# Kernel optimization log

Hardware: AMD Instinct MI355X
Metric: run time of the kernel (lower is better)

The kernel has to match this reference:

```python
import math
import jax, jax.numpy as jnp
from jax import lax

D_MODEL = 1024
BATCH = 8
SEQ = 8192
DEPTH = 2

D_FF = 2816
N_EVEN = (DEPTH + 1) // 2
N_ODD = DEPTH // 2
S5_WIDTH = D_MODEL // 2
S5_GROUP = 16
S5_GROUPS = S5_WIDTH // S5_GROUP
S5_STATE = 64
GLA_HEADS = 4
GLA_DK = D_MODEL // 4 // GLA_HEADS
GLA_DV = D_MODEL // 2 // GLA_HEADS
GLA_RANK = 16
GLA_GATE_NORM = 16.0
RET_HEADS = 8
RET_DK = D_MODEL // RET_HEADS
RET_DV = 2 * D_MODEL // RET_HEADS
ROPE_BASE = 10000.0
CHUNK = 64
EPS = 1e-6

AB_IN = S5_WIDTH + 2 * GLA_HEADS * GLA_DK + 2 * GLA_HEADS * GLA_DV + 2 * GLA_RANK
AB_OUT = S5_WIDTH + GLA_HEADS * GLA_DV
RET_IN = 2 * RET_HEADS * RET_DK + 2 * RET_HEADS * RET_DV
RET_OUT = RET_HEADS * RET_DV


def rmsnorm(x, g):
    xf = x.astype(jnp.float32)
    y = xf * lax.rsqrt(jnp.mean(xf * xf, axis=-1, keepdims=True) + EPS)
    return (y * g.astype(jnp.float32)).astype(x.dtype)


def head_rmsnorm(o, g):
    y = o * lax.rsqrt(jnp.mean(o * o, axis=-1, keepdims=True) + EPS)
    return y * g.astype(jnp.float32).reshape(o.shape[-2], o.shape[-1])


def swiglu_ffn(h, w1, w2):
    gate, up = jnp.split(h @ w1, 2, axis=-1)
    return (jax.nn.silu(gate) * up) @ w2


def to_heads(t, n_heads):
    b, l, _ = t.shape
    return t.reshape(b, l, n_heads, -1).transpose(0, 2, 1, 3)


def flip_seq(t):
    return jnp.flip(t, axis=2)


def _complex_affine_combine(e1, e2):
    a1r, a1i, b1r, b1i = e1
    a2r, a2i, b2r, b2i = e2
    return (a2r * a1r - a2i * a1i,
            a2r * a1i + a2i * a1r,
            a2r * b1r - a2i * b1i + b2r,
            a2r * b1i + a2i * b1r + b2i)


def s5_bidirectional(u, lam_re, lam_im, b_re, b_im, c_re, c_im, log_dt, d_skip):
    f32 = jnp.float32
    uf = u.astype(f32)
    seq_len = u.shape[1]
    y = uf * d_skip.astype(f32).reshape(S5_GROUPS, S5_GROUP)
    for direction in range(2):
        lr = jnp.minimum(lam_re[direction].astype(f32), -1e-4)
        li = lam_im[direction].astype(f32)
        dt = jnp.exp(log_dt[direction].astype(f32))[:, None]
        mag = jnp.exp(lr * dt)
        ar = mag * jnp.cos(li * dt)
        ai = mag * jnp.sin(li * dt)
        den = lr * lr + li * li
        cr = ((ar - 1.0) * lr + ai * li) / den
        ci = (ai * lr - (ar - 1.0) * li) / den
        br = b_re[direction].astype(f32)
        bi = b_im[direction].astype(f32)
        bbr = cr[..., None] * br - ci[..., None] * bi
        bbi = cr[..., None] * bi + ci[..., None] * br
        bu_r = jnp.einsum('blgp,gnp->blgn', uf, bbr)
        bu_i = jnp.einsum('blgp,gnp->blgn', uf, bbi)
        a_r = jnp.broadcast_to(ar[None, None], (1, seq_len) + ar.shape)
        a_i = jnp.broadcast_to(ai[None, None], (1, seq_len) + ai.shape)
        _, _, xr, xi = lax.associative_scan(_complex_affine_combine, (a_r, a_i, bu_r, bu_i),
                                            reverse=(direction == 1), axis=1)
        y = y + jnp.einsum('blgn,gpn->blgp', xr, c_re[direction].astype(f32)) \
              - jnp.einsum('blgn,gpn->blgp', xi, c_im[direction].astype(f32))
    return y


def gla_chunked(q, k, v, g, strict):
    b_, h_, l_, dk = q.shape
    dv = v.shape[-1]
    n = l_ // CHUNK
    q = q.reshape(b_, h_, n, CHUNK, dk)
    k = k.reshape(b_, h_, n, CHUNK, dk)
    v = v.reshape(b_, h_, n, CHUNK, dv)
    g = g.reshape(b_, h_, n, CHUNK, dk)
    cum = jnp.cumsum(g, axis=3)
    q_dec = q * jnp.exp(cum)
    k_inv = k * jnp.exp(-cum)
    mask = jnp.tril(jnp.ones((CHUNK, CHUNK), dtype=bool), k=-1 if strict else 0)
    scores = jnp.where(mask, jnp.einsum('bhnid,bhnjd->bhnij', q_dec, k_inv), 0.0)
    o_intra = jnp.einsum('bhnij,bhnjv->bhniv', scores, v)
    last = cum[:, :, :, -1:, :]
    kv = jnp.einsum('bhnjd,bhnjv->bhndv', k * jnp.exp(last - cum), v)
    chunk_decay = jnp.exp(last[:, :, :, 0, :])

    def step(state, inp):
        dec, kv_c = inp
        return dec[..., None] * state + kv_c, state

    _, s_before = lax.scan(step, jnp.zeros((b_, h_, dk, dv), jnp.float32),
                           (jnp.moveaxis(chunk_decay, 2, 0), jnp.moveaxis(kv, 2, 0)))
    s_before = jnp.moveaxis(s_before, 0, 2)
    o_inter = jnp.einsum('bhnid,bhndv->bhniv', q_dec, s_before)
    return (o_intra + o_inter).reshape(b_, h_, l_, dv)


def retention_chunkwise(q, k, v, log_gamma, strict):
    b_, h_, l_, dk = q.shape
    dv = v.shape[-1]
    n = l_ // CHUNK
    q = q.reshape(b_, h_, n, CHUNK, dk)
    k = k.reshape(b_, h_, n, CHUNK, dk)
    v = v.reshape(b_, h_, n, CHUNK, dv)
    idx_i = jnp.arange(CHUNK)
    diff_i = idx_i[:, None] - idx_i[None, :]
    mask = diff_i >= (1 if strict else 0)
    idx = idx_i.astype(jnp.float32)
    diff = jnp.maximum(diff_i, 0).astype(jnp.float32)
    decay_mat = jnp.where(mask[None], jnp.exp(diff[None] * log_gamma[:, None, None]), 0.0)
    scores = jnp.einsum('bhnid,bhnjd->bhnij', q, k) * decay_mat[None, :, None]
    o_intra = jnp.einsum('bhnij,bhnjv->bhniv', scores, v)
    zeta = jnp.exp((CHUNK - 1.0 - idx)[None, :] * log_gamma[:, None])
    xi = jnp.exp((idx + 1.0)[None, :] * log_gamma[:, None])
    kv = jnp.einsum('bhnjd,bhnjv,hj->bhndv', k, v, zeta)
    chunk_decay = jnp.exp(CHUNK * log_gamma)

    def step(state, kv_c):
        return chunk_decay[None, :, None, None] * state + kv_c, state

    _, r_before = lax.scan(step, jnp.zeros((b_, h_, dk, dv), jnp.float32), jnp.moveaxis(kv, 2, 0))
    r_before = jnp.moveaxis(r_before, 0, 2)
    o_inter = jnp.einsum('bhnid,bhndv,hi->bhniv', q, r_before, xi)
    return (o_intra + o_inter).reshape(b_, h_, l_, dv)


def rotary(t):
    dk = t.shape[-1]
    half = dk // 2
    pos = jnp.arange(t.shape[2], dtype=jnp.float32)
    inv = jnp.exp(-math.log(ROPE_BASE) * jnp.arange(half, dtype=jnp.float32) / half)
    ang = pos[:, None] * inv[None, :]
    cos, sin = jnp.cos(ang), jnp.sin(ang)
    t1, t2 = t[..., :half], t[..., half:]
    return jnp.concatenate([t1 * cos - t2 * sin, t1 * sin + t2 * cos], axis=-1)


def s5_gla_mixer(h, w_in, lam_re, lam_im, b_re, b_im, c_re, c_im, log_dt, d_skip, w_glu,
                 w_gk, b_gk, gla_norm, w_out):
    b_, l_, _ = h.shape
    hk = GLA_HEADS * GLA_DK
    hv = GLA_HEADS * GLA_DV
    proj = h @ w_in
    cuts = [S5_WIDTH, S5_WIDTH + hk, S5_WIDTH + 2 * hk, S5_WIDTH + 2 * hk + hv, S5_WIDTH + 2 * hk + 2 * hv]
    u, q, k, v, og, glo = jnp.split(proj, cuts, axis=-1)
    y = s5_bidirectional(u.reshape(b_, l_, S5_GROUPS, S5_GROUP), lam_re, lam_im, b_re, b_im,
                         c_re, c_im, log_dt, d_skip).reshape(b_, l_, S5_WIDTH)
    gy = jax.nn.gelu(y).astype(h.dtype)
    s5_out = gy * jax.nn.sigmoid(gy @ w_glu)
    glo = glo.reshape(b_, l_, 2, GLA_RANK)
    gk = jnp.einsum('blsr,srk->blsk', glo, w_gk) + b_gk
    gk = jax.nn.log_sigmoid(gk.astype(jnp.float32)) / GLA_GATE_NORM
    qh = to_heads(q, GLA_HEADS).astype(jnp.float32) * GLA_DK ** -0.5
    kh = to_heads(k, GLA_HEADS).astype(jnp.float32)
    vh = to_heads(v, GLA_HEADS).astype(jnp.float32)
    gf = to_heads(gk[:, :, 0], GLA_HEADS)
    gb = to_heads(gk[:, :, 1], GLA_HEADS)
    o_f = gla_chunked(qh, kh, vh, gf, strict=False)
    o_b = flip_seq(gla_chunked(flip_seq(qh), flip_seq(kh), flip_seq(vh), flip_seq(gb), strict=True))
    o = head_rmsnorm((o_f + o_b).transpose(0, 2, 1, 3), gla_norm).reshape(b_, l_, hv)
    gla_out = o.astype(h.dtype) * jax.nn.silu(og)
    return jnp.concatenate([s5_out, gla_out], axis=-1) @ w_out


def retention_mixer(h, w_in, ret_norm, w_out):
    b_, l_, _ = h.shape
    hk = RET_HEADS * RET_DK
    hv = RET_HEADS * RET_DV
    q, k, v, og = jnp.split(h @ w_in, [hk, 2 * hk, 2 * hk + hv], axis=-1)
    qh = rotary(to_heads(q, RET_HEADS).astype(jnp.float32))
    kh = rotary(to_heads(k, RET_HEADS).astype(jnp.float32)) * RET_DK ** -0.5
    vh = to_heads(v, RET_HEADS).astype(jnp.float32)
    lg_f = jnp.log1p(-jnp.exp2(-5.0 - jnp.arange(RET_HEADS, dtype=jnp.float32)))
    lg_b = lg_f[::-1]
    o_f = retention_chunkwise(qh, kh, vh, lg_f, strict=False)
    o_b = flip_seq(retention_chunkwise(flip_seq(qh), flip_seq(kh), flip_seq(vh), lg_b, strict=True))
    o = head_rmsnorm((o_f + o_b).transpose(0, 2, 1, 3), ret_norm).reshape(b_, l_, hv)
    return (o.astype(h.dtype) * jax.nn.silu(og)) @ w_out


def setup_inputs(seed: int = 0) -> dict:
    key = jax.random.key(seed)
    ks = jax.random.split(key, 32)
    f32 = jnp.float32

    def nrm(k, shape, scale):
        return jax.random.normal(k, shape, f32) * scale

    def gain(k, shape):
        return 1.0 + 0.02 * jax.random.normal(k, shape, f32)

    n_idx = jnp.arange(S5_STATE, dtype=f32)
    return {
        'x': nrm(ks[0], (BATCH, SEQ, D_MODEL), 1.0),
        'ffn1_norm': gain(ks[1], (DEPTH, D_MODEL)),
        'ffn1_w1': nrm(ks[2], (DEPTH, D_MODEL, 2 * D_FF), D_MODEL ** -0.5),
        'ffn1_w2': nrm(ks[3], (DEPTH, D_FF, D_MODEL), D_FF ** -0.5),
        'mix_norm': gain(ks[4], (DEPTH, D_MODEL)),
        'ffn2_norm': gain(ks[5], (DEPTH, D_MODEL)),
        'ffn2_w1': nrm(ks[6], (DEPTH, D_MODEL, 2 * D_FF), D_MODEL ** -0.5),
        'ffn2_w2': nrm(ks[7], (DEPTH, D_FF, D_MODEL), D_FF ** -0.5),
        'ab_w_in': nrm(ks[8], (N_EVEN, D_MODEL, AB_IN), D_MODEL ** -0.5),
        's5_lambda_re': -0.5 + 0.01 * jax.random.normal(ks[9], (N_EVEN, 2, S5_GROUPS, S5_STATE), f32),
        's5_lambda_im': math.pi * n_idx + 0.01 * jax.random.normal(ks[10], (N_EVEN, 2, S5_GROUPS, S5_STATE), f32),
        's5_b_re': nrm(ks[11], (N_EVEN, 2, S5_GROUPS, S5_STATE, S5_GROUP), (2 * S5_GROUP) ** -0.5),
        's5_b_im': nrm(ks[12], (N_EVEN, 2, S5_GROUPS, S5_STATE, S5_GROUP), (2 * S5_GROUP) ** -0.5),
        's5_c_re': nrm(ks[13], (N_EVEN, 2, S5_GROUPS, S5_GROUP, S5_STATE), (2 * S5_STATE) ** -0.5),
        's5_c_im': nrm(ks[14], (N_EVEN, 2, S5_GROUPS, S5_GROUP, S5_STATE), (2 * S5_STATE) ** -0.5),
        's5_log_dt': jax.random.uniform(ks[15], (N_EVEN, 2, S5_GROUPS), f32, math.log(1e-3), math.log(1e-1)),
        's5_d': nrm(ks[16], (N_EVEN, S5_WIDTH), 1.0),
        's5_w_glu': nrm(ks[17], (N_EVEN, S5_WIDTH, S5_WIDTH), S5_WIDTH ** -0.5),
        'gla_w_gk': nrm(ks[18], (N_EVEN, 2, GLA_RANK, GLA_HEADS * GLA_DK), GLA_RANK ** -0.5),
        'gla_b_gk': nrm(ks[19], (N_EVEN, 2, GLA_HEADS * GLA_DK), 0.1),
        'gla_norm': gain(ks[20], (N_EVEN, GLA_HEADS * GLA_DV)),
        'ab_w_out': nrm(ks[21], (N_EVEN, AB_OUT, D_MODEL), AB_OUT ** -0.5),
        'ret_w_in': nrm(ks[22], (N_ODD, D_MODEL, RET_IN), D_MODEL ** -0.5),
        'ret_norm': gain(ks[23], (N_ODD, RET_OUT)),
# ... rest of the reference not shown
```

## Files before the change

kernel.hip:

```cpp
#include <hip/hip_runtime.h>
#include <hip/hip_cooperative_groups.h>
#include <cstdio>
#include <cstdint>
namespace cg = cooperative_groups;

#ifndef ONE_LAUNCH
#define ONE_LAUNCH 1
#endif

#ifndef PHASE_MASK
#define PHASE_MASK 0xffffffffffull
#endif
#define EN(n) (((PHASE_MASK) >> (n)) & 1ull)
#ifndef PROBE_MASK
#define PROBE_MASK 0ull
#endif
#define LAS __attribute__((address_space(3)))
typedef unsigned short bf16_t;
typedef short bf16x8 __attribute__((ext_vector_type(8)));
typedef float f32x4 __attribute__((ext_vector_type(4)));
typedef float f32x2 __attribute__((ext_vector_type(2)));
typedef unsigned u32x2 __attribute__((ext_vector_type(2)));
typedef unsigned u32x4 __attribute__((ext_vector_type(4)));
__device__ __forceinline__ u32x4 mk4(unsigned a, unsigned b, unsigned c, unsigned d) { return (u32x4){a, b, c, d}; }
__device__ __forceinline__ u32x2 mk2(unsigned a, unsigned b) { return (u32x2){a, b}; }
__device__ __forceinline__ f32x2 mkf2(float a, float b) { return (f32x2){a, b}; }

constexpr int NTHR = 512;
constexpr int LDS_BYTES = 147456;
constexpr int NPHASE = 32;

struct Params { const float* in[26]; float* out; unsigned char* ws; };
typedef const __attribute__((address_space(4))) Params* CP;

constexpr size_t MiB = 1ull << 20;
constexpr size_t OFF_W1 = 0, SZ_W1 = 11 * MiB;
constexpr size_t OFF_W2 = 44 * MiB, SZ_W2 = 5 * MiB + MiB / 2;
constexpr size_t OFF_WIN0 = 66 * MiB;
constexpr size_t OFF_WGLU = 70 * MiB + MiB / 2;
constexpr size_t OFF_WOUT0 = 71 * MiB;
constexpr size_t OFF_WIN1 = 73 * MiB;
constexpr size_t OFF_WOUT1 = 85 * MiB;
constexpr size_t OFF_ROPE = 89 * MiB;
constexpr size_t OFF_KTAB = 93 * MiB;
constexpr size_t OFF_S5P = 97 * MiB;
constexpr size_t OFF_XN = 98 * MiB;
constexpr size_t OFF_R = 226 * MiB;
constexpr size_t OFF_ACT = OFF_R;
constexpr size_t OFF_PQ = OFF_R;
constexpr size_t OFF_AS5 = OFF_R + 224 * MiB;
constexpr size_t OFF_E = OFF_R + 304 * MiB;
constexpr size_t OFF_KG = OFF_R + 352 * MiB;
constexpr size_t OFF_H = OFF_R + 432 * MiB;
constexpr size_t OFF_GST = OFF_R + 448 * MiB;
constexpr size_t OFF_GDEC = OFF_R + 704 * MiB;
constexpr size_t OFF_GY = OFF_R + 706 * MiB;
constexpr size_t OFF_PROJ1 = OFF_R;
constexpr size_t OFF_RST = OFF_R + 384 * MiB;
constexpr size_t OFF_SSQ = 998 * MiB;
constexpr int SSN = 65536 * 16;
constexpr size_t OFF_XB2 = OFF_R + 448 * MiB;
constexpr size_t OFF_OBUF = OFF_R + 640 * MiB;

__device__ __forceinline__ int otid() { int t = threadIdx.x; asm volatile("" : "+v"(t)); return t; }
__device__ __forceinline__ int obid() { int t = blockIdx.x; asm volatile("" : "+s"(t)); return t; }
__device__ __forceinline__ bf16_t f2bf(float f) { unsigned u = __float_as_uint(f); u += 0x7FFFu + ((u >> 16) & 1u); return (bf16_t)(u >> 16); }
__device__ __forceinline__ float bf2f(unsigned b) { return __uint_as_float(b << 16); }
typedef __bf16 bf16x2_t __attribute__((ext_vector_type(2)));
typedef float f32x2_t __attribute__((ext_vector_type(2)));
__device__ __forceinline__ unsigned pack2(float lo, float hi) { const f32x2_t v = {lo, hi}; const bf16x2_t b = __builtin_convertvector(v, bf16x2_t); return __builtin_bit_cast(unsigned, b); }
__device__ __forceinline__ float bflo(unsigned w) { return __uint_as_float(w << 16); }
__device__ __forceinline__ float bfhi(unsigned w) { return __uint_as_float(w & 0xffff0000u); }
__device__ __forceinline__ float fast_sigmoid(float x) { return __builtin_amdgcn_rcpf(1.0f + __expf(-x)); }
__device__ __forceinline__ float silu_f(float x) { return x * fast_sigmoid(x); }
__device__ __forceinline__ float gelu_tanh(float x) { const float u = 0.7978845608028654f * (x + 0.044715f * x * x * x); return x * fast_sigmoid(2.0f * u); }

namespace pg8 {
constexpr int BM = 256, BK = 64, HALF = 128, HTB = HALF * BK * 2, STAGE_BYTES = 8 * HTB, NXCD = 8, WGM = 8;
__device__ __forceinline__ int lds_byte(int r, int c) { const int st = (r >> 4) * 2 + (c >> 5), rr = r & 15, cc = c & 31, ob = rr * 64 + cc * 2; return st * 1024 + (ob ^ (((ob >> 9) & 1) << 5)); }
__device__ __forceinline__ void stage_rc(int b, int& R, int& C) { const int st = b / 1024, sb = b % 1024, swz = sb ^ (((sb >> 9) & 1) << 5); R = (st >> 1) * 16 + swz / 64; C = (st & 1) * 32 + (swz % 64) / 2; }

__device__ __forceinline__ int perm32(int rho) { const int n = rho >> 4, i = rho & 15; return 8 * (i >> 2) + 4 * n + (i & 3); }
struct Unit { int pm, pn, bz; };
struct Gemm { const bf16_t* A; const bf16_t* Bt; int lda, ldb, K, nM, nN, nB; size_t strideA, strideB; };

struct Sched {
    int nM, nN, nwg, total, G, c;
    __device__ void init(int nM_, int nN_, int nB_, int G_, int c_) { nM = nM_; nN = nN_; nwg = nM * nN; total = nwg * nB_; G = G_; c = c_; }
    __device__ bool next(int i, Unit& u) const {
        const long L = (long)i * G + c; if (L >= total) return false;
        u.bz = (int)(L / nwg); int wgid = (int)(L % nwg);
        { const int q = nwg / NXCD, r = nwg % NXCD, xcd = wgid % NXCD, off = wgid / NXCD; wgid = (xcd < r ? xcd * (q + 1) : r * (q + 1) + (xcd - r) * q) + off; }
        const int nig = WGM * nN, gid = wgid / nig, fm = gid * WGM, gsz = (nM - fm) < WGM ? (nM - fm) : WGM;
        u.pm = fm + ((wgid % nig) % gsz); u.pn = (wgid % nig) / gsz; return true;
    }
};

template <class Epi>
__device__ __forceinline__ void gemm_phase(LAS unsigned char* lds, const Gemm g, const Epi& E) {
    const int tid = otid(), wid = __builtin_amdgcn_readfirstlane(tid >> 6), lane = tid & 63, wr = wid >> 2, wc = wid & 3, fr = lane & 15, fq = lane >> 4;
    const int nt = g.K / BK;
    Sched S; S.init(g.nM, g.nN, g.nB, (int)gridDim.x, obid());
    unsigned voffA[2], voffB[2];
#pragma unroll
    for (int i = 0; i < 2; ++i) { int R, C; stage_rc(tid * 16 + i * 8192, R, C); const int Rb = Epi::PERM ? ((R & ~31) + perm32(R & 31)) : R;
        voffA[i] = (unsigned)(R * g.lda + C) * 2u; voffB[i] = (unsigned)(Rb * g.ldb + C) * 2u; }
    const size_t kstep = (size_t)(BK * 2);
    const size_t hstepA = (size_t)HALF * g.lda * 2, hstepB = (size_t)HALF * g.ldb * 2;
    const size_t tstepA = 2 * hstepA, tstepB = 2 * hstepB;
    const unsigned ldsw = (unsigned)wid * 1024u;
    const int aoff = lds_byte(wr * 64 + fr, fq * 8), boff = lds_byte(wc * 32 + fr, fq * 8);
#define PG8_SA(b, h) (((b) * 2 + (h)) * HTB)
#define PG8_SB(b, h) ((4 + (b) * 2 + (h)) * HTB)
#define PG8_STAGE(bufoff, gbase, voff) do { _Pragma("unroll") for (int _i = 0; _i < 2; ++_i) \
        __builtin_amdgcn_global_load_lds((const unsigned*)((const char*)(gbase) + (voff)[_i]), (LAS unsigned*)(lds + (bufoff) + ldsw + _i * 8192), 16, 0, 0); } while (0)
#define PG8_LDA(dst, b, h) do { _Pragma("unroll") for (int m = 0; m < 4; ++m) _Pragma("unroll") for (int k = 0; k < 2; ++k) dst[m][k] = *(const LAS bf16x8*)(lds + PG8_SA(b, h) + aoff + m * 2048 + k * 1024); } while (0)
#define PG8_LDB(dst, b, h) do { _Pragma("unroll") for (int n = 0; n < 2; ++n) _Pragma("unroll") for (int k = 0; k < 2; ++k) dst[n][k] = *(const LAS bf16x8*)(lds + PG8_SB(b, h) + boff + n * 2048 + k * 1024); } while (0)
#define PG8_MMA(ai, bj, At, Bt) do { __builtin_amdgcn_s_setprio(1); _Pragma("unroll") for (int m = 0; m < 4; ++m) _Pragma("unroll") for (int n = 0; n < 2; ++n) _Pragma("unroll") for (int k = 0; k < 2; ++k) \
        acc[ai][bj][m][n] = __builtin_amdgcn_mfma_f32_16x16x32_bf16(Bt[n][k], At[m][k], acc[ai][bj][m][n], 0, 0, 0); __builtin_amdgcn_s_setprio(0); } while (0)
#define PG8_WAIT_V(n) asm volatile("s_waitcnt vmcnt(" #n ")" ::: "memory")
#define PG8_WAIT_L(n) asm volatile("s_waitcnt lgkmcnt(" #n ")" ::: "memory")
#define PG8_BAR __builtin_amdgcn_s_barrier()
#define PG8_SCHED __builtin_amdgcn_sched_barrier(0)
    Unit cur, nxt; int ui = 0;
    if (!S.next(0, cur)) return;
    int tag0 = -1, tag1 = -1, tag2 = -1, tag3 = -1; LAS float* rstab = (LAS float*)(lds + STAGE_BYTES);
    if constexpr (Epi::RSTD) {
        { Unit t_; for (int i = 0; S.next(i, t_); ++i) { const int pm = t_.pm; if (pm == tag0 || pm == tag1 || pm == tag2 || pm == tag3) continue;
                if (tag0 < 0) tag0 = pm; else if (tag1 < 0) tag1 = pm; else if (tag2 < 0) tag2 = pm; else tag3 = pm; } }
#pragma unroll
        for (int sl = 0; sl < 2; ++sl) { const int slot = (tid >> 8) + 2 * sl; const int pm = slot == 0 ? tag0 : slot == 1 ? tag1 : slot == 2 ? tag2 : tag3;
            if (pm >= 0) { const f32x4* p = (const f32x4*)(E.SS + ((size_t)pm * 256 + (tid & 255)) * 16); const f32x4 a = p[0], b = p[1], c = p[2], d = p[3]; const f32x4 t = (a + b) + (c + d);
                rstab[slot * 256 + (tid & 255)] = rsqrtf(((t[0] + t[1]) + (t[2] + t[3])) * (1.0f / 1024.0f) + 1e-6f); } }
        __syncthreads();
    }
    f32x4 acc[2][2][4][2];
#pragma unroll
    for (int a = 0; a < 2; ++a)
#pragma unroll
        for (int b = 0; b < 2; ++b)
#pragma unroll
            for (int m = 0; m < 4; ++m)
#pragma unroll
                for (int n = 0; n < 2; ++n) acc[a][b][m][n] = (f32x4){0.f, 0.f, 0.f, 0.f};
// ... 502 lines not shown
    float v = -0.0317486983145803f;
    v = h == 1 ? -0.015748356968139168f : v; v = h == 2 ? -0.007843177461025893f : v; v = h == 3 ? -0.003913899321136329f : v; v = h == 4 ? -0.0019550348358033506f : v;
    v = h == 5 ? -0.0009770396478266127f : v; v = h == 6 ? -0.0004884004981088745f : v; v = h == 7 ? -0.0002441704321739145f : v; return v;
}

struct KRaw { uint4 a, b; f32x4 c0, c1, s0, s1; };
__device__ __forceinline__ KRaw rot_load(const bf16_t* rowp, const float* cs, const float* sn, int dq) {
    KRaw k; k.a = *(const uint4*)(rowp + dq); k.b = *(const uint4*)(rowp + 64 + dq);
    k.c0 = *(const f32x4*)(cs + dq); k.c1 = *(const f32x4*)(cs + dq + 4); k.s0 = *(const f32x4*)(sn + dq); k.s1 = *(const f32x4*)(sn + dq + 4); return k;
}
__device__ __forceinline__ void rot_apply(const KRaw& k, float (&r1)[8], float (&r2)[8]) {
    const unsigned aw[4] = {k.a.x, k.a.y, k.a.z, k.a.w}, bw[4] = {k.b.x, k.b.y, k.b.z, k.b.w};
#pragma unroll
    for (int i = 0; i < 8; ++i) { const float t1 = (i & 1) ? bfhi(aw[i >> 1]) : bflo(aw[i >> 1]), t2 = (i & 1) ? bfhi(bw[i >> 1]) : bflo(bw[i >> 1]);
        const float cv = i < 4 ? k.c0[i & 3] : k.c1[i & 3], sv = i < 4 ? k.s0[i & 3] : k.s1[i & 3]; r1[i] = t1 * cv - t2 * sv; r2[i] = t1 * sv + t2 * cv; }
}
__device__ __forceinline__ void load_rot(const bf16_t* rowp, const float* cs, const float* sn, int dq, float (&r1)[8], float (&r2)[8]) { const KRaw k = rot_load(rowp, cs, sn, dq); rot_apply(k, r1, r2); }

__device__ void ret_a_unit(CP P, int hf, int unit, LAS unsigned char* lds) {
    const int vh = (unit >> 3) & 1, ur = (unit & 7) | ((unit >> 4) << 3), sc = ur & 31, h = (ur >> 5) & 7, bl = ur >> 8;
    const bf16_t* PR = (const bf16_t*)(P->ws + OFF_PROJ1); bf16_t* RST = (bf16_t*)(P->ws + OFF_RST);
    const float* cs = (const float*)(P->ws + OFF_ROPE); const float* sn = cs + 8192 * 64;
    const int tid = otid(), lane = tid & 63, wid = tid >> 6;
    const size_t r0 = (size_t)bl * 8192 + sc * 256;
    const float lgf = ret_lg(h), lgb = ret_lg(7 - h);
    LAS bf16_t* kf = (LAS bf16_t*)lds;
    LAS bf16_t* kb = (LAS bf16_t*)(lds + 17408);
    LAS bf16_t* Vs = (LAS bf16_t*)(lds + 34816);
    f32x4 acc[4][4];
#pragma unroll
    for (int a = 0; a < 4; ++a)
#pragma unroll
        for (int n = 0; n < 4; ++n) acc[a][n] = (f32x4){0.f, 0.f, 0.f, 0.f};
    const int mb = (wid >> 1) * 4, nb = (wid & 1) * 4;
    const LAS bf16_t* kA = (mb >= 8) ? kb : kf; const int dt0 = (mb & 7) * 16;
    const int pj = tid >> 3, pdq = (tid & 7) * 8, pv16 = (tid & 7) * 16;
    const bf16_t* kbase = PR + (r0 + pj) * 6144 + 1024 + h * 128; const bf16_t* vbase = PR + (r0 + pj) * 6144 + 2048 + h * 256 + vh * 128 + pv16;
    KRaw kr = rot_load(kbase, cs + (sc * 256 + pj) * 64, sn + (sc * 256 + pj) * 64, pdq);
    uint4 vr0 = *(const uint4*)(vbase), vr1 = *(const uint4*)(vbase + 8);
    for (int jb = 0; jb < 4; ++jb) {
        { const int j = pj, dq = pdq, J = jb * 64 + j; float r1[8], r2[8];
            rot_apply(kr, r1, r2);
            const float sf = 0.08838834764831845f * __expf((float)(255 - J) * lgf), sb = 0.08838834764831845f * __expf((float)J * lgb);
            *(LAS u32x4*)(kf + j * 136 + dq) = mk4(pack2(r1[0] * sf, r1[1] * sf), pack2(r1[2] * sf, r1[3] * sf), pack2(r1[4] * sf, r1[5] * sf), pack2(r1[6] * sf, r1[7] * sf));
            *(LAS u32x4*)(kf + j * 136 + 64 + dq) = mk4(pack2(r2[0] * sf, r2[1] * sf), pack2(r2[2] * sf, r2[3] * sf), pack2(r2[4] * sf, r2[5] * sf), pack2(r2[6] * sf, r2[7] * sf));
            *(LAS u32x4*)(kb + j * 136 + dq) = mk4(pack2(r1[0] * sb, r1[1] * sb), pack2(r1[2] * sb, r1[3] * sb), pack2(r1[4] * sb, r1[5] * sb), pack2(r1[6] * sb, r1[7] * sb));
            *(LAS u32x4*)(kb + j * 136 + 64 + dq) = mk4(pack2(r2[0] * sb, r2[1] * sb), pack2(r2[2] * sb, r2[3] * sb), pack2(r2[4] * sb, r2[5] * sb), pack2(r2[6] * sb, r2[7] * sb));
            *(LAS u32x4*)(Vs + j * 136 + pv16) = mk4(vr0.x, vr0.y, vr0.z, vr0.w); *(LAS u32x4*)(Vs + j * 136 + pv16 + 8) = mk4(vr1.x, vr1.y, vr1.z, vr1.w); }
        lds_barrier();
        if (jb < 3) { const int J = (jb + 1) * 64 + pj; kr = rot_load(kbase + (size_t)(jb + 1) * 64 * 6144, cs + (sc * 256 + J) * 64, sn + (sc * 256 + J) * 64, pdq);
            vr0 = *(const uint4*)(vbase + (size_t)(jb + 1) * 64 * 6144); vr1 = *(const uint4*)(vbase + (size_t)(jb + 1) * 64 * 6144 + 8); }
#pragma unroll
        for (int ks = 0; ks < 2; ++ks) { bf16x8 af[4], bfr[4];
#pragma unroll
            for (int a = 0; a < 4; ++a) af[a] = frag_tr(kA + ks * 32 * 136 + dt0 + a * 16, 136, lane);
#pragma unroll
            for (int n = 0; n < 4; ++n) bfr[n] = frag_tr(Vs + ks * 32 * 136 + (nb + n) * 16, 136, lane);
#pragma unroll
            for (int a = 0; a < 4; ++a)
#pragma unroll
                for (int n = 0; n < 4; ++n) acc[a][n] = __builtin_amdgcn_mfma_f32_16x16x32_bf16(bfr[n], af[a], acc[a][n], 0, 0, 0); }
        lds_barrier();
    }
#pragma unroll
    for (int a = 0; a < 4; ++a) { const int row = (mb + a) * 16 + (lane & 15), dir = row >> 7, d = row & 127;
        bf16_t* out = RST + ((size_t)(((bl * 8 + h) * 2 + dir) * 32 + sc)) * 32768 + d * 256 + vh * 128 + 4 * (lane >> 4);
#pragma unroll
        for (int n = 0; n < 4; ++n) { uint2 w; w.x = pack2(acc[a][n][0], acc[a][n][1]); w.y = pack2(acc[a][n][2], acc[a][n][3]); *(uint2*)(out + (nb + n) * 16) = w; } }
}

__device__ void phase_ret_b(CP P) {
    bf16_t* RST = (bf16_t*)(P->ws + OFF_RST);
    for (int idx = obid() * NTHR + otid(); idx < 64 * 4096; idx += gridDim.x * NTHR) {
        const int bhd = idx >> 12, e = (idx & 4095) * 8, dir = bhd & 1, h = (bhd >> 1) & 7;
        const float dec = __expf(256.0f * ret_lg(dir == 0 ? h : 7 - h));
        f32x4 S0 = (f32x4){0.f, 0.f, 0.f, 0.f}, S1 = S0;
#pragma unroll 8
        for (int cc = 0; cc < 32; ++cc) { const int c = dir == 0 ? cc : 31 - cc; bf16_t* p = RST + ((size_t)(bhd * 32 + c)) * 32768 + e;
            const uint4 t = *(const uint4*)p; uint4 o; o.x = pack2(S0[0], S0[1]); o.y = pack2(S0[2], S0[3]); o.z = pack2(S1[0], S1[1]); o.w = pack2(S1[2], S1[3]); *(uint4*)p = o;
            S0 = dec * S0 + (f32x4){bflo(t.x), bfhi(t.x), bflo(t.y), bfhi(t.y)}; S1 = dec * S1 + (f32x4){bflo(t.z), bfhi(t.z), bflo(t.w), bfhi(t.w)}; }
    }
}

__device__ __forceinline__ bf16x8 frag_tr_p(const LAS bf16_t* T, int ld, int lane) {
    const int g = lane >> 4, qq = (lane & 15) >> 2, p = lane & 3;
    LAS bf16_t* a = (LAS bf16_t*)T + (4 * g + qq) * ld + 4 * p;
    const s16x4 lo = __builtin_amdgcn_ds_read_tr16_b64_v4i16((LAS s16x4*)a);
    const s16x4 hi = __builtin_amdgcn_ds_read_tr16_b64_v4i16((LAS s16x4*)(a + 16 * ld));
    return (bf16x8){lo[0], lo[1], lo[2], lo[3], hi[0], hi[1], hi[2], hi[3]};
}
typedef unsigned u32x4b __attribute__((ext_vector_type(4)));

__device__ void ret_c_unit(CP P, int hf, int unit, LAS unsigned char* lds) {
    const int rh = (unit >> 3) & 1, ur = (unit & 7) | ((unit >> 4) << 3), sc = ur & 31, h = (ur >> 5) & 7, bl = ur >> 8;
    const bf16_t* PR = (const bf16_t*)(P->ws + OFF_PROJ1); const bf16_t* RST = (const bf16_t*)(P->ws + OFF_RST);
    const float* cs = (const float*)(P->ws + OFF_ROPE); const float* sn = cs + 8192 * 64;
    const int tid = otid(), lane = tid & 63, wid = tid >> 6;
    const size_t r0 = (size_t)bl * 8192 + sc * 256;
    const float lgf = ret_lg(h), lgb = ret_lg(7 - h);
    LAS bf16_t* qs = (LAS bf16_t*)lds;
    LAS bf16_t* ksb = (LAS bf16_t*)(lds + 34816);
    LAS bf16_t* Vsb = (LAS bf16_t*)(lds + 69632);
    LAS float* red = (LAS float*)(lds + 137216);
#pragma unroll
    for (int rep = 0; rep < 2; ++rep) { const int i = (tid >> 3) + rep * 64, dq = (tid & 7) * 8, I = rh * 128 + i, pos = sc * 256 + I; float r1[8], r2[8];
        load_rot(PR + (r0 + I) * 6144 + h * 128, cs + pos * 64, sn + pos * 64, dq, r1, r2);
        *(LAS u32x4*)(qs + i * 136 + dq) = mk4(pack2(r1[0], r1[1]), pack2(r1[2], r1[3]), pack2(r1[4], r1[5]), pack2(r1[6], r1[7]));
        *(LAS u32x4*)(qs + i * 136 + 64 + dq) = mk4(pack2(r2[0], r2[1]), pack2(r2[2], r2[3]), pack2(r2[4], r2[5]), pack2(r2[6], r2[7])); }
    f32x4 acc[2][8];
#pragma unroll
    for (int r = 0; r < 2; ++r)
#pragma unroll
        for (int n = 0; n < 8; ++n) acc[r][n] = (f32x4){0.f, 0.f, 0.f, 0.f};
    const int mi2 = (wid & 3) * 2, nb = (wid >> 2) * 8;
    const int pj = tid >> 3, pdq = (tid & 7) * 8, pv32 = (tid & 7) * 32;
    const bf16_t* kbase = PR + (r0 + pj) * 6144 + 1024 + h * 128; const bf16_t* vbase = PR + (r0 + pj) * 6144 + 2048 + h * 256 + pv32;
    KRaw kr = rot_load(kbase, cs + (sc * 256 + pj) * 64, sn + (sc * 256 + pj) * 64, pdq);
    uint4 vr[4];
#pragma unroll
    for (int hh = 0; hh < 4; ++hh) vr[hh] = *(const uint4*)(vbase + hh * 8);
    uint4 st[4];
    const bf16_t* sbase = RST + ((size_t)((bl * 8 + h) * 2) * 32 + sc) * 32768;
    for (int kb = 0; kb < 4; ++kb) {
        LAS bf16_t* ks = ksb + (kb & 1) * (64 * 136); LAS bf16_t* Vs = Vsb + (kb & 1) * (64 * 264);
        { const int j = pj, dq = pdq; float r1[8], r2[8];
            rot_apply(kr, r1, r2);
            const float s = 0.08838834764831845f;
            *(LAS u32x4*)(ks + j * 136 + dq) = mk4(pack2(r1[0] * s, r1[1] * s), pack2(r1[2] * s, r1[3] * s), pack2(r1[4] * s, r1[5] * s), pack2(r1[6] * s, r1[7] * s));
            *(LAS u32x4*)(ks + j * 136 + 64 + dq) = mk4(pack2(r2[0] * s, r2[1] * s), pack2(r2[2] * s, r2[3] * s), pack2(r2[4] * s, r2[5] * s), pack2(r2[6] * s, r2[7] * s));
#pragma unroll
            for (int hh = 0; hh < 4; ++hh) *(LAS u32x4*)(Vs + j * 264 + pv32 + hh * 8) = mk4(vr[hh].x, vr[hh].y, vr[hh].z, vr[hh].w); }
        lds_barrier();
        if (kb < 3) { const int J = (kb + 1) * 64 + pj; kr = rot_load(kbase + (size_t)(kb + 1) * 64 * 6144, cs + (sc * 256 + J) * 64, sn + (sc * 256 + J) * 64, pdq);
#pragma unroll
            for (int hh = 0; hh < 4; ++hh) vr[hh] = *(const uint4*)(vbase + (size_t)(kb + 1) * 64 * 6144 + hh * 8); }
        else {
#pragma unroll
            for (int i = 0; i < 4; ++i) { const int idx = tid + i * NTHR, v8 = (idx & 31) * 8, dd = idx >> 5; st[i] = *(const uint4*)(sbase + dd * 256 + v8); } }
        bf16x8 pf[2][2];
#pragma unroll
        for (int r = 0; r < 2; ++r) { f32x4 s4[4]; const int I = rh * 128 + (mi2 + r) * 16 + (lane & 15);
#pragma unroll
            for (int tj = 0; tj < 4; ++tj) s4[tj] = (f32x4){0.f, 0.f, 0.f, 0.f};
#pragma unroll
            for (int k = 0; k < 4; ++k) { const bf16x8 aq = *(const LAS bf16x8*)(qs + ((mi2 + r) * 16 + (lane & 15)) * 136 + k * 32 + (lane >> 4) * 8);
#pragma unroll
                for (int tj = 0; tj < 4; ++tj) { const bf16x8 bq = *(const LAS bf16x8*)(ks + (tj * 16 + (lane & 15)) * 136 + k * 32 + (lane >> 4) * 8);
                    s4[tj] = __builtin_amdgcn_mfma_f32_16x16x32_bf16(bq, aq, s4[tj], 0, 0, 0); } }
#pragma unroll
            for (int tj = 0; tj < 4; ++tj)
#pragma unroll
                for (int jj = 0; jj < 4; ++jj) { const int df = I - (kb * 64 + tj * 16 + 4 * (lane >> 4) + jj); const float dm = df >= 0 ? __expf((float)df * lgf) : __expf((float)(-df) * lgb); s4[tj][jj] *= dm; }
#pragma unroll
            for (int k2 = 0; k2 < 2; ++k2) { const f32x4 a0 = s4[2 * k2], a1 = s4[2 * k2 + 1];
                const u32x4b pw_ = (u32x4b){pack2(a0[0], a0[1]), pack2(a0[2], a0[3]), pack2(a1[0], a1[1]), pack2(a1[2], a1[3])}; pf[r][k2] = __builtin_bit_cast(bf16x8, pw_); }
            __builtin_amdgcn_sched_barrier(0); }
        __builtin_amdgcn_sched_barrier(0);
#pragma unroll
        for (int k2 = 0; k2 < 2; ++k2)
#pragma unroll
            for (int n = 0; n < 8; ++n) { const bf16x8 bfr = frag_tr_p(Vs + k2 * 32 * 264 + (nb + n) * 16, 264, lane);
#pragma unroll
                for (int r = 0; r < 2; ++r) acc[r][n] = __builtin_amdgcn_mfma_f32_16x16x32_bf16(bfr, pf[r][k2], acc[r][n], 0, 0, 0); }
        __builtin_amdgcn_sched_barrier(0);
    }
    uint2 ogr[2][8];
    float xf[2], xb[2];
#pragma unroll
    for (int r = 0; r < 2; ++r) { const int I = rh * 128 + (mi2 + r) * 16 + (lane & 15); xf[r] = __expf((float)(I + 1) * lgf); xb[r] = __expf((float)(256 - I) * lgb);
        const bf16_t* ogp = PR + (r0 + I) * 6144 + 4096 + h * 256 + 4 * (lane >> 4);
#pragma unroll
        for (int n = 0; n < 8; ++n) ogr[r][n] = *(const uint2*)(ogp + (nb + n) * 16); }
    for (int sl = 0; sl < 4; ++sl) { const int dir = sl >> 1, dh = sl & 1; LAS bf16_t* Vs = Vsb + (sl & 1) * (64 * 264);
#pragma unroll
        for (int i = 0; i < 4; ++i) { const int idx = tid + i * NTHR, v8 = (idx & 31) * 8, dd = idx >> 5; *(LAS u32x4*)(Vs + dd * 264 + v8) = mk4(st[i].x, st[i].y, st[i].z, st[i].w); }
        lds_barrier();
        if (sl < 3) { const int nd = (sl + 1) >> 1, nh = (sl + 1) & 1; const bf16_t* sp = sbase + (size_t)nd * 32 * 32768 + (size_t)nh * 64 * 256;
#pragma unroll
            for (int i = 0; i < 4; ++i) { const int idx = tid + i * NTHR, v8 = (idx & 31) * 8, dd = idx >> 5; st[i] = *(const uint4*)(sp + dd * 256 + v8); } }
#pragma unroll
        for (int k2 = 0; k2 < 2; ++k2) { bf16x8 af[2];
#pragma unroll
            for (int r = 0; r < 2; ++r) { const u32x4 w = *(const LAS u32x4*)(qs + ((mi2 + r) * 16 + (lane & 15)) * 136 + dh * 64 + k2 * 32 + (lane >> 4) * 8); const float xs = dir == 0 ? xf[r] : xb[r];
                const u32x4b sw = (u32x4b){pack2(bflo(w[0]) * xs, bfhi(w[0]) * xs), pack2(bflo(w[1]) * xs, bfhi(w[1]) * xs), pack2(bflo(w[2]) * xs, bfhi(w[2]) * xs), pack2(bflo(w[3]) * xs, bfhi(w[3]) * xs)};
                af[r] = __builtin_bit_cast(bf16x8, sw); }
#pragma unroll
            for (int n = 0; n < 8; ++n) { const bf16x8 bfr = frag_tr(Vs + k2 * 32 * 264 + (nb + n) * 16, 264, lane);
#pragma unroll
                for (int r = 0; r < 2; ++r) acc[r][n] = __builtin_amdgcn_mfma_f32_16x16x32_bf16(bfr, af[r], acc[r][n], 0, 0, 0); } }
    }
    { float ss[2];
#pragma unroll
        for (int r = 0; r < 2; ++r) { ss[r] = 0.f;
#pragma unroll
            for (int n = 0; n < 8; ++n) ss[r] += acc[r][n][0] * acc[r][n][0] + acc[r][n][1] * acc[r][n][1] + acc[r][n][2] * acc[r][n][2] + acc[r][n][3] * acc[r][n][3];
            ss[r] += __shfl_xor(ss[r], 16); ss[r] += __shfl_xor(ss[r], 32);
            if ((lane >> 4) == 0) red[((mi2 + r) * 16 + (lane & 15)) * 2 + (wid >> 2)] = ss[r]; }
        lds_barrier();
#pragma unroll
        for (int r = 0; r < 2; ++r) { const int i = (mi2 + r) * 16 + (lane & 15);
            const float rstd = rsqrtf((red[i * 2] + red[i * 2 + 1]) * (1.0f / 256.0f) + 1e-6f);
            const float* gn = P->in[23] + h * 256 + 4 * (lane >> 4);
            bf16_t* op = (bf16_t*)(P->ws + OFF_OBUF) + (r0 + rh * 128 + i) * 2048 + h * 256 + 4 * (lane >> 4);
#pragma unroll
            for (int n = 0; n < 8; ++n) { const int v = (nb + n) * 16; const uint2 og = ogr[r][n]; const f32x4 g4 = *(const f32x4*)(gn + v);
                uint2 w; w.x = pack2(acc[r][n][0] * rstd * g4[0] * silu_f(bflo(og.x)), acc[r][n][1] * rstd * g4[1] * silu_f(bfhi(og.x)));
                w.y = pack2(acc[r][n][2] * rstd * g4[2] * silu_f(bflo(og.y)), acc[r][n][3] * rstd * g4[3] * silu_f(bfhi(og.y)));
                *(uint2*)(op + v) = w; } } }
    lds_barrier();
}

__global__ void __launch_bounds__(NTHR, 2) mega(Params Pval, int ph0, int ph1) {
    extern __shared__ __attribute__((aligned(16))) unsigned char lds_raw[];
    LAS unsigned char* lds = (LAS unsigned char*)lds_raw;
    for (int ph = ph0; ph < ph1; ++ph) {
        CP P = (CP)__builtin_amdgcn_kernarg_segment_ptr(); asm volatile("" : "+s"(P));
        unsigned char* ws = P->ws;
        bf16_t* XN = (bf16_t*)(ws + OFF_XN); bf16_t* ACT = (bf16_t*)(ws + OFF_ACT); float* X = P->out;
        if (ph == 1 || ph == 4 || ph == 11 || ph == 14 || ph == 17 || ph == 28) continue;
        const int reps = (((unsigned long long)(PROBE_MASK) >> ph) & 1ull) ? 2 : 1;
        for (int rep = 0; rep < reps; ++rep) {
        float* SSQ = (float*)(ws + OFF_SSQ); bf16_t* XB2 = (bf16_t*)(ws + OFF_XB2);
        int ffn = -1, sub = 0;
        if (ph >= 2 && ph <= 3) { ffn = 0; sub = ph - 1; } else if (ph >= 12 && ph <= 13) { ffn = 1; sub = ph - 11; }
        else if (ph >= 15 && ph <= 16) { ffn = 2; sub = ph - 14; } else if (ph >= 29 && ph <= 30) { ffn = 3; sub = ph - 28; }
        if (ph == 0) { if (EN(0)) phase_prologue(P, lds); }
        else if (ffn >= 0) {
            const float* xin = (ffn == 0) ? P->in[0] : X;
            const float* ssin = SSQ + (size_t)(ffn == 0 ? 0 : ffn == 1 ? 2 : ffn == 2 ? 3 : 5) * SSN;
            if (sub == 1) { if (EN(2)) { if (ffn == 0) phase_kmat(P);
                pg8::Gemm g{ffn == 1 ? XB2 : XN, (const bf16_t*)(ws + OFF_W1 + (size_t)ffn * SZ_W1), 1024, 1024, 1024, 256, 22, 1, 0, 0}; EpiSwiGLU e{ACT, ssin}; pg8::gemm_phase(lds, g, e); } }
            else { if (EN(3)) { pg8::Gemm g{ACT, (const bf16_t*)(ws + OFF_W2 + (size_t)ffn * SZ_W2), 2816, 2816, 2816, 256, 4, 1, 0, 0};
                float* ssout = SSQ + (size_t)(ffn == 0 ? 1 : ffn == 1 ? 3 : 4) * SSN;
                if (ffn == 3) { EpiResid<false> e{xin, X, nullptr, nullptr, 0.5f}; pg8::gemm_phase(lds, g, e); }
                else { EpiResid<true> e{xin, X, XN, ssout, 0.5f}; pg8::gemm_phase(lds, g, e); } } }
        }
        else if (ph == 5) { if (EN(4)) { pg8::Gemm g{XN, (const bf16_t*)(ws + OFF_WIN0), 1024, 1024, 1024, 256, 9, 1, 0, 0}; EpiWin0 e{(bf16_t*)(ws + OFF_AS5), (bf16_t*)(ws + OFF_PQ), SSQ + SSN}; pg8::gemm_phase(lds, g, e); } }
        else if (ph == 6) { if (EN(5)) {
            if (EN(16)) { pg8::Gemm g{(const bf16_t*)(ws + OFF_AS5), (const bf16_t*)(ws + OFF_H), 1280, 1024, 1024, 4, 1, 32, (size_t)1024 * 1280, (size_t)256 * 1024}; EpiS5E e{(float*)(ws + OFF_E)}; pg8::gemm_phase(lds, g, e); }
            __syncthreads();
            if (EN(17)) for (int u = obid(); u < 4096; u += gridDim.x) gla_a_unit(P, u, lds);
        } }
        else if (ph == 7) { if (EN(6)) { phase_s5_scan(P); phase_gla_b(P); } }
        else if (ph == 8) { if (EN(7)) {
            if (EN(18)) { pg8::Gemm g{(const bf16_t*)(ws + OFF_AS5), (const bf16_t*)(ws + OFF_KG), 1280, 1280, 1280, 4, 4, 32, (size_t)1024 * 1280, (size_t)1024 * 1280}; EpiS5Y e{(bf16_t*)(ws + OFF_GY)}; pg8::gemm_phase(lds, g, e); }
            __syncthreads();
            if (EN(19)) for (int u = obid(); u < 4096; u += gridDim.x) gla_c_unit(P, u, lds);
        } }
        else if (ph == 9) { if (EN(8)) { pg8::Gemm g{(const bf16_t*)(ws + OFF_GY), (const bf16_t*)(ws + OFF_WGLU), 512, 512, 512, 256, 2, 1, 0, 0}; EpiGLU e{(const bf16_t*)(ws + OFF_GY), XN}; pg8::gemm_phase(lds, g, e); } }
        else if (ph == 10) { if (EN(9)) { pg8::Gemm g{XN, (const bf16_t*)(ws + OFF_WOUT0), 1024, 1024, 1024, 256, 4, 1, 0, 0}; EpiResid<true> e{X, X, XB2, SSQ + 2 * SSN, 1.0f}; pg8::gemm_phase(lds, g, e); } }
        else if (ph >= 18 && ph <= 27) {
            const int hf = (ph - 18) / 5, s = (ph - 18) % 5;
            if (s == 0) { if (EN(10)) { pg8::Gemm g{XN + (size_t)hf * 32768 * 1024, (const bf16_t*)(ws + OFF_WIN1), 1024, 1024, 1024, 128, 24, 1, 0, 0}; EpiBf16 e{(bf16_t*)(ws + OFF_PROJ1), 6144, SSQ + 4 * SSN + (size_t)hf * 32768 * 16}; pg8::gemm_phase(lds, g, e); } }
            else if (s == 1) { if (EN(11)) for (int u = obid(); u < 2048; u += gridDim.x) ret_a_unit(P, hf, u, lds); }
            else if (s == 2) { if (EN(12)) phase_ret_b(P); }
            else if (s == 3) { if (EN(13)) for (int u = obid(); u < 2048; u += gridDim.x) ret_c_unit(P, hf, u, lds); }
            else { if (EN(14)) { pg8::Gemm g{(const bf16_t*)(ws + OFF_OBUF), (const bf16_t*)(ws + OFF_WOUT1), 2048, 2048, 2048, 128, 4, 1, 0, 0};
                float* Xh = X + (size_t)hf * 32768 * 1024; EpiResid<true> e{Xh, Xh, XN + (size_t)hf * 32768 * 1024, SSQ + 5 * SSN + (size_t)hf * 32768 * 16, 1.0f}; pg8::gemm_phase(lds, g, e); } }
        }
        else if (ph == 31) { if (EN(15)) phase_norm<true>(X, P->in[25], nullptr, nullptr, X, 0, (int)gridDim.x, 0, 65536); }
        if (rep + 1 < reps) __syncthreads();
        }
        if (ph + 1 < ph1) cg::this_grid().sync();
    }
}

extern "C" void kernel_launch(void* const* d_in, const int* in_sizes, int n_in, void* d_out, int out_size, void* d_ws, size_t ws_size, hipStream_t stream) {
    static int inited = 0;
    if (!inited) { (void)hipFuncSetAttribute((const void*)mega, hipFuncAttributeMaxDynamicSharedMemorySize, LDS_BYTES); inited = 1; }
    Params p{};
    for (int i = 0; i < 26; ++i) p.in[i] = (const float*)d_in[i];
    p.out = (float*)d_out; p.ws = (unsigned char*)d_ws;
    if (ws_size < OFF_R + 770 * MiB) fprintf(stderr, "kernel_launch: workspace too small (%zu)\n", ws_size);
    const int grid = 256;
#if ONE_LAUNCH
    int ph0 = 0, ph1 = NPHASE; void* args[] = {&p, &ph0, &ph1};
    hipError_t e = hipLaunchCooperativeKernel((const void*)mega, dim3(grid), dim3(NTHR), args, LDS_BYTES, stream);
    if (e != hipSuccess) fprintf(stderr, "cooperative launch failed: %s\n", hipGetErrorString(e));
#else
    for (int ph = 0; ph < NPHASE; ++ph) hipLaunchKernelGGL(mega, dim3(grid), dim3(NTHR), LDS_BYTES, stream, p, ph, ph + 1);
#endif
}
```

Measured before the change: 8.515 ms.

## Replace cooperative grid sync with custom atomic barrier and restage retention P via LDS

Replaces cg::this_grid().sync() after every phase except the first with a hand-written atomic-counter grid barrier in workspace memory, reset by a memset before launch. The goal is lower per-phase synchronisation cost across the many phases. Separately, the retention intra-chunk kernel drops double-buffered K/V LDS. It computes score tiles with a helper MFMA routine and stores decayed P through LDS, and precomputes decay-scaled Q into LDS instead of rescaling inside the inner loop. The custom barrier has a spin timeout that could silently break correctness, and the single-buffered LDS adds extra barriers.

```diff
diff --git a/kernel.hip b/kernel.hip
--- a/kernel.hip
+++ b/kernel.hip
@@ -60,6 +60,7 @@
 constexpr size_t OFF_SSQ = 998 * MiB;
 constexpr int SSN = 65536 * 16;
 constexpr size_t OFF_XB2 = OFF_R + 448 * MiB;
+constexpr size_t OFF_BAR = 1023 * MiB;
 constexpr size_t OFF_OBUF = OFF_R + 640 * MiB;
 
 __device__ __forceinline__ int otid() { int t = threadIdx.x; asm volatile("" : "+v"(t)); return t; }
@@ -728,15 +729,6 @@
     }
 }
 
-__device__ __forceinline__ bf16x8 frag_tr_p(const LAS bf16_t* T, int ld, int lane) {
-    const int g = lane >> 4, qq = (lane & 15) >> 2, p = lane & 3;
-    LAS bf16_t* a = (LAS bf16_t*)T + (4 * g + qq) * ld + 4 * p;
-    const s16x4 lo = __builtin_amdgcn_ds_read_tr16_b64_v4i16((LAS s16x4*)a);
-    const s16x4 hi = __builtin_amdgcn_ds_read_tr16_b64_v4i16((LAS s16x4*)(a + 16 * ld));
-    return (bf16x8){lo[0], lo[1], lo[2], lo[3], hi[0], hi[1], hi[2], hi[3]};
-}
-typedef unsigned u32x4b __attribute__((ext_vector_type(4)));
-
 __device__ void ret_c_unit(CP P, int hf, int unit, LAS unsigned char* lds) {
     const int rh = (unit >> 3) & 1, ur = (unit & 7) | ((unit >> 4) << 3), sc = ur & 31, h = (ur >> 5) & 7, bl = ur >> 8;
     const bf16_t* PR = (const bf16_t*)(P->ws + OFF_PROJ1); const bf16_t* RST = (const bf16_t*)(P->ws + OFF_RST);
@@ -745,9 +737,11 @@
     const size_t r0 = (size_t)bl * 8192 + sc * 256;
     const float lgf = ret_lg(h), lgb = ret_lg(7 - h);
     LAS bf16_t* qs = (LAS bf16_t*)lds;
-    LAS bf16_t* ksb = (LAS bf16_t*)(lds + 34816);
-    LAS bf16_t* Vsb = (LAS bf16_t*)(lds + 69632);
-    LAS float* red = (LAS float*)(lds + 137216);
+    LAS bf16_t* ks = (LAS bf16_t*)(lds + 34816);
+    LAS bf16_t* Ps = (LAS bf16_t*)(lds + 52224);
+    LAS bf16_t* Vs = (LAS bf16_t*)(lds + 70656);
+    LAS float* red = (LAS float*)(lds + 104448);
+    LAS bf16_t* qx = ks;
 #pragma unroll
     for (int rep = 0; rep < 2; ++rep) { const int i = (tid >> 3) + rep * 64, dq = (tid & 7) * 8, I = rh * 128 + i, pos = sc * 256 + I; float r1[8], r2[8];
         load_rot(PR + (r0 + I) * 6144 + h * 128, cs + pos * 64, sn + pos * 64, dq, r1, r2);
@@ -768,7 +762,6 @@
     uint4 st[4];
     const bf16_t* sbase = RST + ((size_t)((bl * 8 + h) * 2) * 32 + sc) * 32768;
     for (int kb = 0; kb < 4; ++kb) {
-        LAS bf16_t* ks = ksb + (kb & 1) * (64 * 136); LAS bf16_t* Vs = Vsb + (kb & 1) * (64 * 264);
         { const int j = pj, dq = pdq; float r1[8], r2[8];
             rot_apply(kr, r1, r2);
             const float s = 0.08838834764831845f;
@@ -783,41 +776,38 @@
         else {
 #pragma unroll
             for (int i = 0; i < 4; ++i) { const int idx = tid + i * NTHR, v8 = (idx & 31) * 8, dd = idx >> 5; st[i] = *(const uint4*)(sbase + dd * 256 + v8); } }
-        bf16x8 pf[2][2];
-#pragma unroll
-        for (int r = 0; r < 2; ++r) { f32x4 s4[4]; const int I = rh * 128 + (mi2 + r) * 16 + (lane & 15);
-#pragma unroll
-            for (int tj = 0; tj < 4; ++tj) s4[tj] = (f32x4){0.f, 0.f, 0.f, 0.f};
-#pragma unroll
-            for (int k = 0; k < 4; ++k) { const bf16x8 aq = *(const LAS bf16x8*)(qs + ((mi2 + r) * 16 + (lane & 15)) * 136 + k * 32 + (lane >> 4) * 8);
-#pragma unroll
-                for (int tj = 0; tj < 4; ++tj) { const bf16x8 bq = *(const LAS bf16x8*)(ks + (tj * 16 + (lane & 15)) * 136 + k * 32 + (lane >> 4) * 8);
-                    s4[tj] = __builtin_amdgcn_mfma_f32_16x16x32_bf16(bq, aq, s4[tj], 0, 0, 0); } }
-#pragma unroll
-            for (int tj = 0; tj < 4; ++tj)
-#pragma unroll
-                for (int jj = 0; jj < 4; ++jj) { const int df = I - (kb * 64 + tj * 16 + 4 * (lane >> 4) + jj); const float dm = df >= 0 ? __expf((float)df * lgf) : __expf((float)(-df) * lgb); s4[tj][jj] *= dm; }
-#pragma unroll
-            for (int k2 = 0; k2 < 2; ++k2) { const f32x4 a0 = s4[2 * k2], a1 = s4[2 * k2 + 1];
-                const u32x4b pw_ = (u32x4b){pack2(a0[0], a0[1]), pack2(a0[2], a0[3]), pack2(a1[0], a1[1]), pack2(a1[2], a1[3])}; pf[r][k2] = __builtin_bit_cast(bf16x8, pw_); }
-            __builtin_amdgcn_sched_barrier(0); }
-        __builtin_amdgcn_sched_barrier(0);
-#pragma unroll
-        for (int k2 = 0; k2 < 2; ++k2)
-#pragma unroll
-            for (int n = 0; n < 8; ++n) { const bf16x8 bfr = frag_tr_p(Vs + k2 * 32 * 264 + (nb + n) * 16, 264, lane);
-#pragma unroll
-                for (int r = 0; r < 2; ++r) acc[r][n] = __builtin_amdgcn_mfma_f32_16x16x32_bf16(bfr, pf[r][k2], acc[r][n], 0, 0, 0); }
-        __builtin_amdgcn_sched_barrier(0);
+#pragma unroll
+        for (int tr = 0; tr < 2; ++tr)
+#pragma unroll
+            for (int tc = 0; tc < 2; ++tc) { const int ti = mi2 + tr, tj = (wid >> 2) * 2 + tc; f32x4 s = (f32x4){0.f, 0.f, 0.f, 0.f};
+                s = mma16(qs + ti * 16 * 136, 136, ks + tj * 16 * 136, 136, 128, s, lane);
+                const int i = ti * 16 + (lane & 15), j0 = tj * 16 + 4 * (lane >> 4), I = rh * 128 + i; float pv[4];
+#pragma unroll
+                for (int jj = 0; jj < 4; ++jj) { const int df = I - (kb * 64 + j0 + jj); const float dm = df >= 0 ? __expf((float)df * lgf) : __expf((float)(-df) * lgb); pv[jj] = s[jj] * dm; }
+                *(LAS u32x2*)(Ps + i * 72 + j0) = mk2(pack2(pv[0], pv[1]), pack2(pv[2], pv[3])); }
+        lds_barrier();
+#pragma unroll
+        for (int k2 = 0; k2 < 2; ++k2) { bf16x8 af[2], bfr[8];
+#pragma unroll
+            for (int r = 0; r < 2; ++r) af[r] = *(const LAS bf16x8*)(Ps + ((mi2 + r) * 16 + (lane & 15)) * 72 + k2 * 32 + (lane >> 4) * 8);
+#pragma unroll
+            for (int n = 0; n < 8; ++n) bfr[n] = frag_tr(Vs + k2 * 32 * 264 + (nb + n) * 16, 264, lane);
+#pragma unroll
+            for (int r = 0; r < 2; ++r)
+#pragma unroll
+                for (int n = 0; n < 8; ++n) acc[r][n] = __builtin_amdgcn_mfma_f32_16x16x32_bf16(bfr[n], af[r], acc[r][n], 0, 0, 0); }
+        lds_barrier();
     }
     uint2 ogr[2][8];
-    float xf[2], xb[2];
-#pragma unroll
-    for (int r = 0; r < 2; ++r) { const int I = rh * 128 + (mi2 + r) * 16 + (lane & 15); xf[r] = __expf((float)(I + 1) * lgf); xb[r] = __expf((float)(256 - I) * lgb);
-        const bf16_t* ogp = PR + (r0 + I) * 6144 + 4096 + h * 256 + 4 * (lane >> 4);
+#pragma unroll
+    for (int r = 0; r < 2; ++r) { const bf16_t* ogp = PR + (r0 + rh * 128 + (mi2 + r) * 16 + (lane & 15)) * 6144 + 4096 + h * 256 + 4 * (lane >> 4);
 #pragma unroll
         for (int n = 0; n < 8; ++n) ogr[r][n] = *(const uint2*)(ogp + (nb + n) * 16); }
-    for (int sl = 0; sl < 4; ++sl) { const int dir = sl >> 1, dh = sl & 1; LAS bf16_t* Vs = Vsb + (sl & 1) * (64 * 264);
+    for (int sl = 0; sl < 4; ++sl) { const int dir = sl >> 1, dh = sl & 1;
+        if (dh == 0) { const int i = tid >> 2, c32 = (tid & 3) * 32, I = rh * 128 + i; const float xs = dir == 0 ? __expf((float)(I + 1) * lgf) : __expf((float)(256 - I) * lgb);
+#pragma unroll
+            for (int hh = 0; hh < 4; ++hh) { const u32x4 w = *(const LAS u32x4*)(qs + i * 136 + c32 + hh * 8);
+                *(LAS u32x4*)(qx + i * 136 + c32 + hh * 8) = mk4(pack2(bflo(w[0]) * xs, bfhi(w[0]) * xs), pack2(bflo(w[1]) * xs, bfhi(w[1]) * xs), pack2(bflo(w[2]) * xs, bfhi(w[2]) * xs), pack2(bflo(w[3]) * xs, bfhi(w[3]) * xs)); } }
 #pragma unroll
         for (int i = 0; i < 4; ++i) { const int idx = tid + i * NTHR, v8 = (idx & 31) * 8, dd = idx >> 5; *(LAS u32x4*)(Vs + dd * 264 + v8) = mk4(st[i].x, st[i].y, st[i].z, st[i].w); }
         lds_barrier();
@@ -825,15 +815,16 @@
 #pragma unroll
             for (int i = 0; i < 4; ++i) { const int idx = tid + i * NTHR, v8 = (idx & 31) * 8, dd = idx >> 5; st[i] = *(const uint4*)(sp + dd * 256 + v8); } }
 #pragma unroll
-        for (int k2 = 0; k2 < 2; ++k2) { bf16x8 af[2];
-#pragma unroll
-            for (int r = 0; r < 2; ++r) { const u32x4 w = *(const LAS u32x4*)(qs + ((mi2 + r) * 16 + (lane & 15)) * 136 + dh * 64 + k2 * 32 + (lane >> 4) * 8); const float xs = dir == 0 ? xf[r] : xb[r];
-                const u32x4b sw = (u32x4b){pack2(bflo(w[0]) * xs, bfhi(w[0]) * xs), pack2(bflo(w[1]) * xs, bfhi(w[1]) * xs), pack2(bflo(w[2]) * xs, bfhi(w[2]) * xs), pack2(bflo(w[3]) * xs, bfhi(w[3]) * xs)};
-                af[r] = __builtin_bit_cast(bf16x8, sw); }
-#pragma unroll
-            for (int n = 0; n < 8; ++n) { const bf16x8 bfr = frag_tr(Vs + k2 * 32 * 264 + (nb + n) * 16, 264, lane);
-#pragma unroll
-                for (int r = 0; r < 2; ++r) acc[r][n] = __builtin_amdgcn_mfma_f32_16x16x32_bf16(bfr, af[r], acc[r][n], 0, 0, 0); } }
+        for (int k2 = 0; k2 < 2; ++k2) { bf16x8 af[2], bfr[8];
+#pragma unroll
+            for (int r = 0; r < 2; ++r) af[r] = *(const LAS bf16x8*)(qx + ((mi2 + r) * 16 + (lane & 15)) * 136 + dh * 64 + k2 * 32 + (lane >> 4) * 8);
+#pragma unroll
+            for (int n = 0; n < 8; ++n) bfr[n] = frag_tr(Vs + k2 * 32 * 264 + (nb + n) * 16, 264, lane);
+#pragma unroll
+            for (int r = 0; r < 2; ++r)
+#pragma unroll
+                for (int n = 0; n < 8; ++n) acc[r][n] = __builtin_amdgcn_mfma_f32_16x16x32_bf16(bfr[n], af[r], acc[r][n], 0, 0, 0); }
+        lds_barrier();
     }
     { float ss[2];
 #pragma unroll
@@ -856,9 +847,25 @@
     lds_barrier();
 }
 
+__device__ __forceinline__ void grid_barrier(unsigned* cnt, unsigned target) {
+    asm volatile("s_waitcnt vmcnt(0)" ::: "memory");
+    __syncthreads();
+    if (threadIdx.x == 0) {
+        __builtin_amdgcn_fence(__ATOMIC_RELEASE, "agent");
+        asm volatile("s_waitcnt vmcnt(0)" ::: "memory");
+        (void)__hip_atomic_fetch_add(cnt, 1u, __ATOMIC_RELAXED, __HIP_MEMORY_SCOPE_AGENT);
+        unsigned spins = 0;
+        while (__hip_atomic_load(cnt, __ATOMIC_RELAXED, __HIP_MEMORY_SCOPE_AGENT) < target) { __builtin_amdgcn_s_sleep(2); if (++spins > (1u << 24)) break; }
+        __builtin_amdgcn_fence(__ATOMIC_ACQUIRE, "agent");
+        asm volatile("s_waitcnt vmcnt(0)" ::: "memory");
+    }
+    __syncthreads();
+}
+
 __global__ void __launch_bounds__(NTHR, 2) mega(Params Pval, int ph0, int ph1) {
     extern __shared__ __attribute__((aligned(16))) unsigned char lds_raw[];
     LAS unsigned char* lds = (LAS unsigned char*)lds_raw;
+    unsigned nbar = 0;
     for (int ph = ph0; ph < ph1; ++ph) {
         CP P = (CP)__builtin_amdgcn_kernarg_segment_ptr(); asm volatile("" : "+s"(P));
         unsigned char* ws = P->ws;
@@ -907,7 +914,8 @@
         else if (ph == 31) { if (EN(15)) phase_norm<true>(X, P->in[25], nullptr, nullptr, X, 0, (int)gridDim.x, 0, 65536); }
         if (rep + 1 < reps) __syncthreads();
         }
-        if (ph + 1 < ph1) cg::this_grid().sync();
+        if (ph + 1 < ph1) { if (ph == 0) cg::this_grid().sync();
+            else { ++nbar; grid_barrier((unsigned*)(P->ws + OFF_BAR), nbar * gridDim.x); } }
     }
 }
 
@@ -920,6 +928,7 @@
     if (ws_size < OFF_R + 770 * MiB) fprintf(stderr, "kernel_launch: workspace too small (%zu)\n", ws_size);
     const int grid = 256;
 #if ONE_LAUNCH
+    (void)hipMemsetAsync((unsigned char*)d_ws + OFF_BAR, 0, 256, stream);
     int ph0 = 0, ph1 = NPHASE; void* args[] = {&p, &ph0, &ph1};
     hipError_t e = hipLaunchCooperativeKernel((const void*)mega, dim3(grid), dim3(NTHR), args, LDS_BYTES, stream);
     if (e != hipSuccess) fprintf(stderr, "cooperative launch failed: %s\n", hipGetErrorString(e));
```

Result: faster. 8.345 ms (-2.0%).
